# Kernel optimization log

Hardware: AMD Instinct MI355X
Metric: run time of the kernel (lower is better)

The kernel has to match this reference:

```python
"""Hybrid decoder layer with parallel head groups (Hymba-style) mixing two causal token mixers.

Each layer: pre-RMSNorm -> ONE combined input projection whose columns are partitioned into
  * head group A: MoBA block-sparse softmax attention (8 heads x 64, QK-norm, T5 relative bias,
    learned top-3 past-block choice + own causal block, gathered keys/values) with a SiLU gate path
  * head group B: gated DeltaNet (4 heads x 128, short causal depthwise conv on q/k/v, L2-normed q/k,
    per-head decay, chunked delta rule) with gated per-head RMSNorm output
Branch outputs are concatenated over head groups -> ONE output projection -> residual add.

Inputs:  x (BATCH, SEQ, D_MODEL) float32 plus learned parameters.
Output:  (BATCH, SEQ, D_MODEL).
"""
import math
import jax, jax.numpy as jnp
from jax import lax

D_MODEL = 1024
BATCH = 4
SEQ = 8192
DEPTH = 1

ATTN_HEADS = 8
ATTN_HEAD_DIM = 64
ATTN_WIDTH = ATTN_HEADS * ATTN_HEAD_DIM
MOBA_BLOCK = 256
MOBA_TOPK = 3
MOBA_Q_BLOCK = 64
REL_BUCKETS = 32
REL_MAX_DISTANCE = 128
DN_HEADS = 4
DN_HEAD_K = 128
DN_HEAD_V = 128
DN_QK_WIDTH = DN_HEADS * DN_HEAD_K
DN_V_WIDTH = DN_HEADS * DN_HEAD_V
DN_CONV_WIDTH = 4
DN_CONV_CH = 2 * DN_QK_WIDTH + DN_V_WIDTH
DN_CHUNK = 64
D_MIX = ATTN_WIDTH + DN_V_WIDTH
IN_COLS = 4 * ATTN_WIDTH + DN_CONV_CH + DN_V_WIDTH + 2 * DN_HEADS
EPS = 1e-6


def rms_norm(x, w):
    xf = x.astype(jnp.float32)
    y = xf * lax.rsqrt(jnp.mean(xf * xf, axis=-1, keepdims=True) + EPS)
    return (y * w.astype(jnp.float32)).astype(x.dtype)


def l2_norm(x):
    xf = x.astype(jnp.float32)
    return xf * lax.rsqrt(jnp.sum(xf * xf, axis=-1, keepdims=True) + EPS)


def t5_bucket(dist):
    """Unidirectional T5 bucket of distance (query_pos - key_pos >= 0)."""
    n = jnp.maximum(dist, 0)
    max_exact = REL_BUCKETS // 2
    nf = jnp.maximum(n, 1).astype(jnp.float32)
    large = max_exact + (jnp.log(nf / max_exact) / math.log(REL_MAX_DISTANCE / max_exact)
                         * (REL_BUCKETS - max_exact)).astype(jnp.int32)
    large = jnp.minimum(large, REL_BUCKETS - 1)
    return jnp.where(n < max_exact, n, large)


def causal_depthwise_conv(u, w):
    k_w, ch = w.shape
    return lax.conv_general_dilated(u, w[:, None, :], window_strides=(1,), padding=[(k_w - 1, 0)],
                                    dimension_numbers=('NWC', 'WIO', 'NWC'), feature_group_count=ch)


def moba_attention(q, k, v, rel_bias):
    """q, k, v: [B, H, S, D] (QK-normed). Each query attends to its own block (causal) plus the
    top-3 fully-past blocks scored by q . mean(k over block); selected blocks are gathered."""
    B, H, S, D = q.shape
    nb = -(-S // MOBA_BLOCK)
    s_pad = nb * MOBA_BLOCK
    padw = ((0, 0), (0, 0), (0, s_pad - S), (0, 0))
    q, k, v = jnp.pad(q, padw), jnp.pad(k, padw), jnp.pad(v, padw)
    k_blocks = k.reshape(B, H, nb, MOBA_BLOCK, D)
    v_blocks = v.reshape(B, H, nb, MOBA_BLOCK, D)
    n_gate = max(nb, MOBA_TOPK)
    k_mean = jnp.mean(k_blocks.astype(jnp.float32), axis=3)
    k_mean = jnp.pad(k_mean, ((0, 0), (0, 0), (0, n_gate - nb), (0, 0)))
    scale = D ** -0.5
    b_ix = jnp.arange(B)[:, None, None, None]
    h_ix = jnp.arange(H)[None, :, None, None]
    blk_ar = jnp.arange(MOBA_BLOCK)
    nqb = s_pad // MOBA_Q_BLOCK
    q_sweep = jnp.moveaxis(q.reshape(B, H, nqb, MOBA_Q_BLOCK, D), 2, 0)

    def one_query_block(args):
        qb, q_blk = args
        q_pos = qb * MOBA_Q_BLOCK + jnp.arange(MOBA_Q_BLOCK)
        own = (qb * MOBA_Q_BLOCK) // MOBA_BLOCK
        gate = jnp.einsum('bhqd,bhnd->bhqn', q_blk.astype(jnp.float32), k_mean)
        gate = jnp.where(jnp.arange(n_gate) < own, gate, -jnp.inf)
        _, idx = lax.top_k(gate, MOBA_TOPK)
        valid = idx < own
        idx = jnp.minimum(idx, nb - 1)
        k_sel = k_blocks[b_ix, h_ix, idx]
        v_sel = v_blocks[b_ix, h_ix, idx]
        s_sel = jnp.einsum('bhqd,bhqsjd->bhqsj', q_blk, k_sel).astype(jnp.float32) * scale
        dist_sel = q_pos[None, None, :, None, None] - (idx[..., None] * MOBA_BLOCK + blk_ar)
        s_sel = s_sel + rel_bias[t5_bucket(dist_sel), h_ix[..., None]]
        s_sel = jnp.where(valid[..., None], s_sel, -jnp.inf)
        k_own = lax.dynamic_index_in_dim(k_blocks, own, axis=2, keepdims=False)
        v_own = lax.dynamic_index_in_dim(v_blocks, own, axis=2, keepdims=False)
        dist_own = q_pos[:, None] - (own * MOBA_BLOCK + blk_ar)[None, :]
        s_own = (jnp.einsum('bhqd,bhjd->bhqj', q_blk, k_own).astype(jnp.float32) * scale
                 + jnp.moveaxis(rel_bias[t5_bucket(dist_own)], -1, 0))
        s_own = jnp.where(dist_own >= 0, s_own, -jnp.inf)
        logits = jnp.concatenate([s_own, s_sel.reshape(B, H, MOBA_Q_BLOCK, MOBA_TOPK * MOBA_BLOCK)], axis=-1)
        p = jax.nn.softmax(logits, axis=-1).astype(v.dtype)
        p_own = p[..., :MOBA_BLOCK]
        p_sel = p[..., MOBA_BLOCK:].reshape(B, H, MOBA_Q_BLOCK, MOBA_TOPK, MOBA_BLOCK)
        return (jnp.einsum('bhqj,bhjd->bhqd', p_own, v_own)
                + jnp.einsum('bhqsj,bhqsjd->bhqd', p_sel, v_sel))

    out = lax.map(one_query_block, (jnp.arange(nqb), q_sweep))
    out = jnp.moveaxis(out, 0, 2).reshape(B, H, s_pad, D)
    return out[:, :, :S]


def gated_delta_rule_chunked(q, k, v, g, beta):
    """S_t = a_t S_{t-1} (I - b_t k_t k_t^T) + b_t k_t v_t^T (state as k->v map), o_t = S_t^T q_t.
    q, k: [B,H,S,DK] L2-normed; v: [B,H,S,DV]; g: [B,H,S] log decay; beta: [B,H,S]. float32."""
    B, H, S, DK = q.shape
    DV = v.shape[-1]
    C = DN_CHUNK
    n = S // C
    q = (q * DK ** -0.5).reshape(B, H, n, C, DK)
    k = k.reshape(B, H, n, C, DK)
    v = v.reshape(B, H, n, C, DV)
    beta = beta.reshape(B, H, n, C)
    g = jnp.cumsum(g.reshape(B, H, n, C), axis=-1)
    incl = jnp.tril(jnp.ones((C, C), dtype=bool))
    strict = jnp.tril(jnp.ones((C, C), dtype=bool), k=-1)
    diff = g[..., :, None] - g[..., None, :]
    decay = jnp.where(incl, jnp.exp(jnp.where(incl, diff, 0.0)), 0.0)
    kb = k * beta[..., None]
    lmat = jnp.where(strict, jnp.einsum('bhnid,bhnjd->bhnij', kb, k) * decay, 0.0)
    amat = lmat + jnp.eye(C, dtype=jnp.float32)
    u = lax.linalg.triangular_solve(amat, v * beta[..., None], left_side=True, lower=True, unit_diagonal=True)
    w = lax.linalg.triangular_solve(amat, kb * jnp.exp(g)[..., None], left_side=True, lower=True, unit_diagonal=True)
    a_intra = jnp.einsum('bhnid,bhnjd->bhnij', q, k) * decay
    q_dec = q * jnp.exp(g)[..., None]
    k_dec = k * jnp.exp(g[..., -1:] - g)[..., None]
    g_last = jnp.exp(g[..., -1])

    def step(state, xs):
        q_i, a_i, w_i, u_i, k_i, gl_i = xs
        v_new = u_i - jnp.einsum('bhcd,bhde->bhce', w_i, state)
        o_i = jnp.einsum('bhcd,bhde->bhce', q_i, state) + jnp.einsum('bhcj,bhje->bhce', a_i, v_new)
        state = state * gl_i[..., None, None] + jnp.einsum('bhcd,bhce->bhde', k_i, v_new)
        return state, o_i

    xs = (jnp.moveaxis(q_dec, 2, 0), jnp.moveaxis(a_intra, 2, 0), jnp.moveaxis(w, 2, 0),
          jnp.moveaxis(u, 2, 0), jnp.moveaxis(k_dec, 2, 0), jnp.moveaxis(g_last, 2, 0))
    _, o = lax.scan(step, jnp.zeros((B, H, DK, DV), jnp.float32), xs)
    return jnp.moveaxis(o, 0, 2).reshape(B, H, S, DV)


def setup_inputs(seed: int = 0) -> dict:
    key = jax.random.key(seed)
    ks = jax.random.split(key, 12)
    f32 = jnp.float32
    x = jax.random.normal(ks[0], (BATCH, SEQ, D_MODEL), f32)
    rel_bias = 0.5 * jax.random.normal(ks[1], (REL_BUCKETS, ATTN_HEADS), f32)
    norm_w = 1.0 + 0.02 * jax.random.normal(ks[2], (DEPTH, D_MODEL), f32)
    w_in = jax.random.normal(ks[3], (DEPTH, D_MODEL, IN_COLS), f32) * D_MODEL ** -0.5
    q_norm_w = 1.0 + 0.02 * jax.random.normal(ks[4], (DEPTH, ATTN_HEAD_DIM), f32)
    k_norm_w = 1.0 + 0.02 * jax.random.normal(ks[5], (DEPTH, ATTN_HEAD_DIM), f32)
    conv_w = jax.random.normal(ks[6], (DEPTH, DN_CONV_WIDTH, DN_CONV_CH), f32) * DN_CONV_WIDTH ** -0.5
    a_log = jnp.log(jax.random.uniform(ks[7], (DEPTH, DN_HEADS), f32, minval=1.0, maxval=16.0))
    dt = jnp.exp(jax.random.uniform(ks[8], (DEPTH, DN_HEADS), f32,
                                    minval=math.log(1e-3), maxval=math.log(1e-1)))
    dt_bias = dt + jnp.log(-jnp.expm1(-dt))
    dn_norm_w = 1.0 + 0.02 * jax.random.normal(ks[9], (DEPTH, DN_HEAD_V), f32)
    w_out = jax.random.normal(ks[10], (DEPTH, D_MIX, D_MODEL), f32) * D_MIX ** -0.5
    return {"x": x, "rel_bias": rel_bias, "norm_w": norm_w, "w_in": w_in,
            "q_norm_w": q_norm_w, "k_norm_w": k_norm_w, "conv_w": conv_w,
            "a_log": a_log, "dt_bias": dt_bias, "dn_norm_w": dn_norm_w, "w_out": w_out}


def reference(x, rel_bias, norm_w, w_in, q_norm_w, k_norm_w, conv_w, a_log, dt_bias, dn_norm_w, w_out):
    B, S, _ = x.shape
    splits = [ATTN_WIDTH, 2 * ATTN_WIDTH, 3 * ATTN_WIDTH, 4 * ATTN_WIDTH,
              4 * ATTN_WIDTH + DN_CONV_CH, 4 * ATTN_WIDTH + DN_CONV_CH + DN_V_WIDTH,
              4 * ATTN_WIDTH + DN_CONV_CH + DN_V_WIDTH + DN_HEADS]
    for layer in range(DEPTH):
        h = rms_norm(x, norm_w[layer])
        proj = jnp.einsum('bsd,dc->bsc', h, w_in[layer])
        q_a, k_a, v_a, z_a, qkv_dn, z_dn, b_dn, a_dn = jnp.split(proj, splits, axis=-1)

        heads_a = lambda t: t.reshape(B, S, ATTN_HEADS, ATTN_HEAD_DIM).transpose(0, 2, 1, 3)
        qa = rms_norm(heads_a(q_a), q_norm_w[layer])
        ka = rms_norm(heads_a(k_a), k_norm_w[layer])
        va = heads_a(v_a)
        o_a = moba_attention(qa, ka, va, rel_bias)
        o_a = o_a.transpose(0, 2, 1, 3).reshape(B, S, ATTN_WIDTH)
        y_a = o_a * jax.nn.silu(z_a)

        qkv_dn = jax.nn.silu(causal_depthwise_conv(qkv_dn, conv_w[layer]))
        q_d, k_d, v_d = jnp.split(qkv_dn, [DN_QK_WIDTH, 2 * DN_QK_WIDTH], axis=-1)
        q_d = l2_norm(q_d.reshape(B, S, DN_HEADS, DN_HEAD_K)).transpose(0, 2, 1, 3)
        k_d = l2_norm(k_d.reshape(B, S, DN_HEADS, DN_HEAD_K)).transpose(0, 2, 1, 3)
        v_d = v_d.reshape(B, S, DN_HEADS, DN_HEAD_V).transpose(0, 2, 1, 3).astype(jnp.float32)
        beta = jax.nn.sigmoid(b_dn.astype(jnp.float32)).transpose(0, 2, 1)
        g = (-jnp.exp(a_log[layer].astype(jnp.float32))
             * jax.nn.softplus(a_dn.astype(jnp.float32) + dt_bias[layer].astype(jnp.float32))).transpose(0, 2, 1)
        o_d = gated_delta_rule_chunked(q_d, k_d, v_d, g, beta)
        o_d = o_d.transpose(0, 2, 1, 3).astype(x.dtype)
        o_d = rms_norm(o_d, dn_norm_w[layer]).reshape(B, S, DN_V_WIDTH)
        y_d = o_d * jax.nn.silu(z_dn)

        y = jnp.concatenate([y_a, y_d], axis=-1)
        x = x + jnp.einsum('bsc,cd->bsd', y, w_out[layer])
    return x
```

## Files before the change

### kernel.hip

```cpp
#include <hip/hip_runtime.h>
#include <stdint.h>
#include <math.h>
#include <cstdio>

typedef unsigned short bf16_t;
typedef short bf16x8 __attribute__((ext_vector_type(8)));
typedef float f32x4 __attribute__((ext_vector_type(4)));
typedef unsigned u32x4 __attribute__((ext_vector_type(4)));

constexpr int NB = 4, SEQ = 8192, DM = 1024, MTOK = NB * SEQ;
constexpr int AH = 8, AD = 64, AW = 512, NBLK = 32;
constexpr int DH = 4, DKH = 128, NCOL = 4104, DCONV = 1536;
constexpr float EPS = 1e-6f;
constexpr float LOG2E = 1.4426950408889634f;
constexpr float QSCALE = 0.125f * LOG2E;

constexpr size_t MiB = 1u << 20;
constexpr size_t WS_CTL = 0, CTL_BYTES = 1 * MiB;
constexpr size_t WS_KMEAN = 512 * 1024;
constexpr size_t WS_WT1 = 1 * MiB;
constexpr size_t WS_WT2 = 9 * MiB;
constexpr size_t WS_BETA = 11 * MiB;
constexpr size_t WS_GDEC = 11 * MiB + 512 * 1024;
constexpr size_t WS_QA = 12 * MiB, WS_KA = 44 * MiB, WS_VA = 76 * MiB;
// ... 1007 lines not shown
}
typedef __attribute__((address_space(3))) const char* lds_cptr;
typedef short v4i16_t __attribute__((ext_vector_type(4)));
__device__ __forceinline__ void kload8(bf16x8*kf,lds_cptr kp){
  kf[0]=*(const __attribute__((address_space(3))) bf16x8*)(kp);      kf[1]=*(const __attribute__((address_space(3))) bf16x8*)(kp+512);
  kf[2]=*(const __attribute__((address_space(3))) bf16x8*)(kp+2048); kf[3]=*(const __attribute__((address_space(3))) bf16x8*)(kp+2560);
  kf[4]=*(const __attribute__((address_space(3))) bf16x8*)(kp+4096); kf[5]=*(const __attribute__((address_space(3))) bf16x8*)(kp+4608);
  kf[6]=*(const __attribute__((address_space(3))) bf16x8*)(kp+6144); kf[7]=*(const __attribute__((address_space(3))) bf16x8*)(kp+6656);
}
__device__ __forceinline__ void kload2(bf16x8*kf,lds_cptr kp,int j){ kf[2*j]=*(const __attribute__((address_space(3))) bf16x8*)(kp+j*2048); kf[2*j+1]=*(const __attribute__((address_space(3))) bf16x8*)(kp+j*2048+512); }
__device__ __forceinline__ s16x4 vtr(lds_cptr p){ return __builtin_bit_cast(s16x4,__builtin_amdgcn_ds_read_tr16_b64_v4i16((__attribute__((address_space(3))) v4i16_t*)p)); }
__device__ __forceinline__ void pv(f32x16*o,int vb,bf16x8 pa0,bf16x8 pa1,bf16x8 pa2,bf16x8 pa3){
  #pragma unroll
  for(int d0=0;d0<2;++d0){s16x4 lo[4],hi[4];
    #pragma unroll
    for(int ks=0;ks<4;++ks){
      asm volatile("ds_read_b64_tr_b16 %0,%1 offset:%c2":"=&v"(lo[ks]):"v"(vb),"i"(d0*4096+ks*1024):"memory");
      asm volatile("ds_read_b64_tr_b16 %0,%1 offset:%c2":"=&v"(hi[ks]):"v"(vb),"i"(d0*4096+ks*1024+512):"memory");}
    asm volatile("s_waitcnt lgkmcnt(0)":::"memory");SBAR();
    #define PK(k) (bf16x8){lo[k][0],lo[k][1],lo[k][2],lo[k][3],hi[k][0],hi[k][1],hi[k][2],hi[k][3]}
    o[d0]=__builtin_amdgcn_mfma_f32_32x32x16_bf16(pa0,PK(0),o[d0],0,0,0);
    o[d0]=__builtin_amdgcn_mfma_f32_32x32x16_bf16(pa1,PK(1),o[d0],0,0,0);
    o[d0]=__builtin_amdgcn_mfma_f32_32x32x16_bf16(pa2,PK(2),o[d0],0,0,0);
    o[d0]=__builtin_amdgcn_mfma_f32_32x32x16_bf16(pa3,PK(3),o[d0],0,0,0);
    #undef PK
  }
}
__device__ __forceinline__ void bandfix(f32x16&p0,f32x16&p1,int t,int qpos,int hi,const float*tb){
  const int kb=64*t+4*hi;
  #pragma unroll
  for(int r=0;r<16;++r){ const int kv=kb+(r&3)+8*(r>>2); const int d0=qpos-kv, d1=d0-32;
    const float b0=tb[d0<0?0:(d0>127?127:d0)], b1=tb[d1<0?0:(d1>127?127:d1)];
    p0[r]=d0<0?NEGBIG:p0[r]+b0; p1[r]=d1<0?NEGBIG:p1[r]+b1; if((r&3)==3)SBAR(); }
}


__device__ __forceinline__ unsigned gate_select(const float*KMEAN,int bh,int qb,const bf16x8*qr,int r32,int hi){
  f32x16 gt=f32x16{};
  const float*km=KMEAN+((size_t)bh*32+r32)*64+hi*8;
  #pragma unroll
  for(int d0=0;d0<4;++d0){ const f32x4 ka=*(const f32x4*)(km+d0*16), kb_=*(const f32x4*)(km+d0*16+4);
    u32x4 w; w.x=cvtpk_s(ka[0],ka[1]); w.y=cvtpk_s(ka[2],ka[3]); w.z=cvtpk_s(kb_[0],kb_[1]); w.w=cvtpk_s(kb_[2],kb_[3]);
    gt=__builtin_amdgcn_mfma_f32_32x32x16_bf16(__builtin_bit_cast(bf16x8,w),qr[d0],gt,0,0,0); }
  float a1=-INFINITY,a2=-INFINITY,a3=-INFINITY;
  const int qbh=qb-4*hi;
  #pragma unroll
  for(int r=0;r<16;++r){ float x=gt[r]; if(crow(r,0)>=qbh)x=-INFINITY; gt[r]=x;
    const float t_=fminf(a1,x); a1=fmaxf(a1,x); const float u_=fminf(a2,t_); a2=fmaxf(a2,t_); a3=fmaxf(a3,u_); }
  const float b1=__shfl_xor(a1,32),b2=__shfl_xor(a2,32),b3=__shfl_xor(a3,32);
  const float th=fmaxf(fmaxf(a3,b3),fmaxf(fminf(a2,b1),fminf(a1,b2)));
  unsigned m_=0u;
  #pragma unroll
  for(int r=0;r<16;++r){ if(gt[r]>=th&&gt[r]>-INFINITY)m_|=1u<<crow(r,0); }
  m_<<=4*hi;
  return m_|(unsigned)__shfl_xor((int)m_,32);
}
__device__ __forceinline__ void route_item(int bh,int qb,const AB&A){
  const int tid=threadIdx.x; int lane=tid&63; asm volatile("":"+v"(lane));
  const int r32=lane&31,hi=lane>>5; const int wid=__builtin_amdgcn_readfirstlane(tid>>6);
  const int s=qb*QB+wid*QBLK+r32;
  const bf16*Qw=A.QA+((size_t)bh*SEQ+s)*PITCH;
  bf16x8 qr[4];
  #pragma unroll
  for(int d0=0;d0<4;++d0)qr[d0]=*reinterpret_cast<const bf16x8*>(&Qw[d0*16+hi*8]);
  const unsigned selmask=gate_select(A.KMEAN,bh,qb,qr,r32,hi);
  if(hi==0)__hip_atomic_store(A.SEL+(size_t)bh*SEQ+s,selmask,__ATOMIC_RELAXED,__HIP_MEMORY_SCOPE_AGENT);
  const unsigned rb=(qb>=1&&hi==0)?(selmask&((1u<<qb)-1u)):0u;
  if(qb>=1){
    unsigned mymask=0u;
    for(int j=0;j<qb;++j){ const unsigned bal=(unsigned)__ballot((rb>>j)&1u); if(lane==j)mymask=bal; }
    unsigned base=0u;
    if(mymask)base=__hip_atomic_fetch_add(A.CNT+((lane==qb-1)?1024:0)+bh*32+lane,(unsigned)__popc(mymask),__ATOMIC_RELAXED,__HIP_MEMORY_SCOPE_AGENT);
    unsigned rbt=rb;
    #pragma unroll
    for(int k=0;k<3;++k){
      const int jj=rbt?(__ffs((int)rbt)-1):0; const bool act=rbt!=0u; rbt&=rbt-1u;
      const unsigned mj=(unsigned)__shfl((int)mymask,jj), bj=(unsigned)__shfl((int)base,jj);
      if(act){ const unsigned pos=bj+(unsigned)__popc(mj&((1u<<r32)-1u)); const bool prev=(jj==qb-1);
        if(pos<(unsigned)(prev?PREVCAP:LISTCAP-PREVCAP)){ unsigned short*dst_=A.LIST+((size_t)bh*32+jj)*LISTCAP+(prev?LISTCAP-PREVCAP:0)+pos; const unsigned val_=(unsigned)(s|(k<<13));
          asm volatile("global_store_short %0, %1, off sc1"::"v"(dst_),"v"(val_):"memory"); } }
    }
  }
}
template<int KIND> __device__ __forceinline__ void attn_group(int bh,int j,unsigned gi,unsigned cnt,const unsigned short*list,const AB&A,char*shm){
  const int tid=threadIdx.x; int lane=tid&63; asm volatile("":"+v"(lane));
  const int r32=lane&31,hi=lane>>5; const int wid=__builtin_amdgcn_readfirstlane(tid>>6);
  const int b=bh>>3,h=bh&7;
  const unsigned lds0=(unsigned)(uintptr_t)shm;
  const float*tb=(const float*)(shm+LDS_TB);
  unsigned entry=0u; int srow;
  if(KIND<2){ const unsigned idx=32u*gi+r32; entry=list[idx<cnt?idx:0u]; srow=(int)(entry&8191u); }
  else srow=256*j+32*(int)gi+r32;
  const bf16*Qw=A.QA+((size_t)bh*SEQ+srow)*PITCH;
  const int vb0=(int)(lds0+LDS_V)+((lane>>4)&1)*32+(lane&3)*8+(4*hi+((lane&15)>>2))*64;
  const char*Kbase=shm+LDS_K; bf16x8 kf[8];
  const lds_cptr shm3=(lds_cptr)shm; const lds_cptr kp0=shm3+LDS_K+hi*1024+r32*16; const lds_cptr vp0=shm3+LDS_V+((lane>>4)&1)*32+(lane&3)*8+(4*hi+((lane&15)>>2))*64;
  constexpr int NT=4;
  bf16x8 qr[4];
  #pragma unroll
  for(int d0=0;d0<4;++d0)qr[d0]=*reinterpret_cast<const bf16x8*>(&Qw[d0*16+hi*8]);
  float l_reg=0.f;f32x16 o[2];o[0]=f32x16{};o[1]=f32x16{};
  const int qpos=srow;
  #define BANDFIX(P0,P1,t) do{ if(KIND==2||(KIND==1&&(t)>=2)){ bandfix(P0,P1,4*j+(t),qpos,hi,tb); } }while(0)
  f32x16 pA0,pA1,pB0,pB1;
  qkt(pA0,pA1,Kbase,qr,r32,hi);asm volatile("s_nop 15\n\ts_nop 7":"+v"(pA0),"+v"(pA1));BANDFIX(pA0,pA1,0);
  _Pragma("unroll") for(int r=0;r<16;++r)pA0[r]=__builtin_amdgcn_exp2f(pA0[r]);
  _Pragma("unroll") for(int r=0;r<16;++r)pA1[r]=__builtin_amdgcn_exp2f(pA1[r]);
  kload8(kf,kp0+SLOTB);
  s16x4 vlo[8],vhi[8]; u32x4 pw0,pw1,pw2,pw3;
  #define PKW(P,B) cvtpk_s(P[B],P[B+1])
  #define PAF(k) __builtin_bit_cast(bf16x8,pw##k)
  #define VFR(i) (bf16x8){vlo[i][0],vlo[i][1],vlo[i][2],vlo[i][3],vhi[i][0],vhi[i][1],vhi[i][2],vhi[i][3]}
  #define PIN(x) asm volatile("":"+v"(x))
  #define GAPA(MF,A0,A1,A2,A3,W0,W1,PW) do{ MF; sacc+=A0; sacc+=A1; sacc+=A2; sacc+=A3; PIN(sacc); W0; W1; PIN(PW); SBAR(); }while(0)
  #define EX(v) __builtin_amdgcn_exp2f(v)
  #define GAPB(MF,X,B) do{ MF; X[B]=EX(X[B]); X[B+1]=EX(X[B+1]); X[B+2]=EX(X[B+2]); X[B+3]=EX(X[B+3]); PIN(X); SBAR(); }while(0)
  #define VRD(i) do{ vlo[i]=vtr(vp_+(((i)>>2)*4096+((i)&3)*1024)); vhi[i]=vtr(vp_+(((i)>>2)*4096+((i)&3)*1024+512)); }while(0)
  #define KRD(G,jj) do{ if(G){ kload2(kf,kp0+((t_)+1)*SLOTB,jj); SBAR(); } }while(0)
  #define STEP(C0,C1,P0,P1,t,GL) do{ SBAR(); constexpr int t_=(t); \
    const lds_cptr vp_=vp0+(t_-1)*SLOTB; const f32x16 zc_=f32x16{}; \
    VRD(0); SBAR(); float sacc=(P0[0]+P0[1]); \
    GAPA(C0=__builtin_amdgcn_mfma_f32_32x32x16_bf16(kf[0],qr[0],zc_,0,0,0), P0[2],P0[3],P0[4],P0[5],     pw0[0]=PKW(P0,0), pw0[1]=PKW(P0,2), pw0); \
    VRD(4); SBAR(); GAPA(C1=__builtin_amdgcn_mfma_f32_32x32x16_bf16(kf[1],qr[0],zc_,0,0,0), P0[6],P0[7],P0[8],P0[9],     pw0[2]=PKW(P0,4), pw0[3]=PKW(P0,6), pw0); \
    VRD(1); SBAR(); GAPA(C0=__builtin_amdgcn_mfma_f32_32x32x16_bf16(kf[2],qr[1],C0,0,0,0),   P0[10],P0[11],P0[12],P0[13], pw1[0]=PKW(P0,8), pw1[1]=PKW(P0,10), pw1); \
    VRD(5); SBAR(); GAPA(C1=__builtin_amdgcn_mfma_f32_32x32x16_bf16(kf[3],qr[1],C1,0,0,0),   P0[14],P0[15],P1[0],P1[1],   pw1[2]=PKW(P0,12),pw1[3]=PKW(P0,14), pw1); \
    VRD(2); SBAR(); GAPA(C0=__builtin_amdgcn_mfma_f32_32x32x16_bf16(kf[4],qr[2],C0,0,0,0),   P1[2],P1[3],P1[4],P1[5],     pw2[0]=PKW(P1,0), pw2[1]=PKW(P1,2), pw2); \
    VRD(6); SBAR(); GAPA(C1=__builtin_amdgcn_mfma_f32_32x32x16_bf16(kf[5],qr[2],C1,0,0,0),   P1[6],P1[7],P1[8],P1[9],     pw2[2]=PKW(P1,4), pw2[3]=PKW(P1,6), pw2); \
    VRD(3); SBAR(); GAPA(C0=__builtin_amdgcn_mfma_f32_32x32x16_bf16(kf[6],qr[3],C0,0,0,0),   P1[10],P1[11],P1[12],P1[13], pw3[0]=PKW(P1,8), pw3[1]=PKW(P1,10), pw3); \
    VRD(7); SBAR(); GAPA(C1=__builtin_amdgcn_mfma_f32_32x32x16_bf16(kf[7],qr[3],C1,0,0,0),   P1[14],P1[15],0.f,0.f,       pw3[2]=PKW(P1,12),pw3[3]=PKW(P1,14), pw3); \
    l_reg+=sacc; \
    BANDFIX(C0,C1,t_); \
    SBAR(); \
    GAPB(o[0]=__builtin_amdgcn_mfma_f32_32x32x16_bf16(PAF(0),VFR(0),o[0],0,0,0), C0,0); \
    GAPB(o[1]=__builtin_amdgcn_mfma_f32_32x32x16_bf16(PAF(0),VFR(4),o[1],0,0,0), C0,4); \
    KRD(GL,0); GAPB(o[0]=__builtin_amdgcn_mfma_f32_32x32x16_bf16(PAF(1),VFR(1),o[0],0,0,0), C0,8); \
    KRD(GL,1); GAPB(o[1]=__builtin_amdgcn_mfma_f32_32x32x16_bf16(PAF(1),VFR(5),o[1],0,0,0), C0,12); \
    KRD(GL,2); GAPB(o[0]=__builtin_amdgcn_mfma_f32_32x32x16_bf16(PAF(2),VFR(2),o[0],0,0,0), C1,0); \
    KRD(GL,3); GAPB(o[1]=__builtin_amdgcn_mfma_f32_32x32x16_bf16(PAF(2),VFR(6),o[1],0,0,0), C1,4); \
    GAPB(o[0]=__builtin_amdgcn_mfma_f32_32x32x16_bf16(PAF(3),VFR(3),o[0],0,0,0), C1,8); \
    GAPB(o[1]=__builtin_amdgcn_mfma_f32_32x32x16_bf16(PAF(3),VFR(7),o[1],0,0,0), C1,12); \
    }while(0)
  STEP(pB0,pB1,pA0,pA1,1,true);
  STEP(pA0,pA1,pB0,pB1,2,true);
  STEP(pB0,pB1,pA0,pA1,3,false);
  { float sacc=pB0[0]+pB0[1]; _Pragma("unroll") for(int r=2;r<16;++r)sacc+=pB0[r]; _Pragma("unroll") for(int r=0;r<16;++r)sacc+=pB1[r]; l_reg+=sacc;
    pw0=(u32x4){PKW(pB0,0),PKW(pB0,2),PKW(pB0,4),PKW(pB0,6)};pw1=(u32x4){PKW(pB0,8),PKW(pB0,10),PKW(pB0,12),PKW(pB0,14)};pw2=(u32x4){PKW(pB1,0),PKW(pB1,2),PKW(pB1,4),PKW(pB1,6)};pw3=(u32x4){PKW(pB1,8),PKW(pB1,10),PKW(pB1,12),PKW(pB1,14)};
    SBAR(); pv(o,vb0+(NT-1)*SLOTB,PAF(0),PAF(1),PAF(2),PAF(3)); }
  #undef PKW
  #undef PAF
  #undef VFR
  #undef PIN
  #undef GAPA
  #undef GAPB
  #undef EX
  #undef VRD
  #undef KRD
  #undef STEP
  #undef BANDFIX
  l_reg+=__shfl_xor(l_reg,32);
  int lane2=threadIdx.x&63; asm volatile("":"+v"(lane2));
  const int r32e=lane2&31,hie=lane2>>5;
  float*wsr=(float*)(shm+LDS_WS)+wid*(WSW/4);
  if(KIND<2){
    if(hie==0){ wsr[r32e*8]=__builtin_amdgcn_rcpf(l_reg); wsr[r32e*8+1]=l_reg; ((unsigned*)wsr)[r32e*8+2]=entry; }
  } else {
    if(hie==0){
      const unsigned selmask=A.SEL[(size_t)bh*SEQ+srow];
      const unsigned rbits=(j>=1)?(selmask&((1u<<j)-1u)):0u; const int nr=__popc(rbits);
      const float*lp=A.LP+((size_t)bh*SEQ+srow)*3; float lk[3]; float lt=l_reg;
      #pragma unroll
      for(int k=0;k<3;++k){ const float t_=lp[k]; lk[k]=(k<nr)?t_:0.f; lt+=lk[k]; }
      const float inv=1.0f/lt;
      wsr[r32e*8]=inv; wsr[r32e*8+1]=lk[0]*inv; wsr[r32e*8+2]=lk[1]*inv; wsr[r32e*8+3]=lk[2]*inv; ((int*)wsr)[r32e*8+4]=nr;
    }
  }
  asm volatile("s_waitcnt lgkmcnt(0)":::"memory");
  float rli[16];
  #pragma unroll
  for(int r=0;r<16;++r)rli[r]=wsr[(crow(r,0)+4*hie)*8];
  { bf16*stg=(bf16*)(shm+LDS_OST)+wid*2048;
    bf16*stgw=stg+(4*hie)*64+r32e;
    #pragma unroll
    for(int r=0;r<16;++r){
      #pragma unroll
      for(int d0=0;d0<2;++d0)stgw[crow(r,0)*64+d0*32]=f2bf(o[d0][r]*rli[r]);}
    asm volatile("s_waitcnt lgkmcnt(0)":::"memory");
    #pragma unroll
    for(int i=0;i<4;++i){const int row=i*8+(lane2>>3),ch=lane2&7; const u32x4 v=*(const u32x4*)(stg+row*64+ch*8);
      if(KIND<2){
        const unsigned e_=((const unsigned*)wsr)[row*8+2]; const unsigned idx=32u*gi+row;
        if(idx<cnt){ const size_t slot=((size_t)bh*SEQ+(e_&8191u))*3+(e_>>13);
          bf16*dst=A.OP+slot*64+ch*8;
          asm volatile("global_store_dwordx4 %0, %1, off sc1\n\ts_nop 1"::"v"(dst),"v"(v):"memory");
          if(ch==0)__hip_atomic_store(A.LP+slot,wsr[row*8+1],__ATOMIC_RELAXED,__HIP_MEMORY_SCOPE_AGENT); }
      } else {
        const size_t rowg=(size_t)bh*SEQ+256*j+32*gi+row; const size_t tok=(size_t)b*SEQ+256*j+32*gi+row; const int nr=((const int*)wsr)[row*8+4];
        float a8[8];
        #pragma unroll
        for(int e=0;e<4;++e){ a8[2*e]=__uint_as_float(v[e]<<16); a8[2*e+1]=__uint_as_float(v[e]&0xffff0000u); }
        const bf16*op=A.OP+(rowg*3)*64+ch*8;
        u32x4 pk[3];
        #pragma unroll
        for(int k=0;k<3;++k) pk[k]=*(const u32x4*)(op+k*64);
        #pragma unroll
        for(int k=0;k<3;++k){ const float f=wsr[row*8+1+k]; const u32x4 p=(k<nr)?pk[k]:(u32x4){0u,0u,0u,0u};
          #pragma unroll
          for(int e=0;e<4;++e){ a8[2*e]+=f*__uint_as_float(p[e]<<16); a8[2*e+1]+=f*__uint_as_float(p[e]&0xffff0000u); } }
        const u32x4 z=*(const u32x4*)(A.ZA+tok*512+h*64+ch*8); u32x4 w;
        #pragma unroll
        for(int e=0;e<4;++e) w[e]=cvtpk_s(a8[2*e]*__uint_as_float(z[e]<<16),a8[2*e+1]*__uint_as_float(z[e]&0xffff0000u));
        *(u32x4*)(A.Y+tok*1024+h*64+ch*8)=w;
      } } }
  asm volatile("s_waitcnt lgkmcnt(0)":::"memory");
}
template<bool OWN> __device__ __forceinline__ void kv_unit(int bh,int j,const AB&A,char*shm){
  const int tid=threadIdx.x; int lane=tid&63; asm volatile("":"+v"(lane));
  const int wid=__builtin_amdgcn_readfirstlane(tid>>6); const int h=bh&7;
  const unsigned lds0=(unsigned)(uintptr_t)shm;
  const bf16*Kh=A.KA+((size_t)bh*SEQ+(size_t)j*256)*PITCH,*Vh=A.VA+((size_t)bh*SEQ+(size_t)j*256)*PITCH;
  const bf16*ksrc=Kh+(long)lane*PITCH+wid*8;
  const bf16*vsrc=Vh+(long)(16*(wid&3)+(lane>>2))*PITCH+(wid>>2)*32+(lane&3)*8;
  const unsigned kdst=lds0+LDS_K+wid*1024, vdst=lds0+LDS_V+wid*1024;
  #pragma unroll
  for(int t=0;t<NKT;++t){ glds16(ksrc+(long)t*KVBLK*PITCH,(unsigned)__builtin_amdgcn_readfirstlane(kdst+t*SLOTB)); glds16(vsrc+(long)t*KVBLK*PITCH,(unsigned)__builtin_amdgcn_readfirstlane(vdst+t*SLOTB)); }
  float*tb=(float*)(shm+LDS_TB);
  if(tid<128) tb[tid]=(A.rel_bias[t5_bucket_dev(tid)*8+h]-A.rel_bias[31*8+h])*1.4426950408889634f;
  asm volatile("s_waitcnt vmcnt(0) lgkmcnt(0)\n\ts_barrier":::"memory");
  if((A.dbg&1)||(OWN&&(A.dbg&2))||(!OWN&&(A.dbg&4))){}
  else if(OWN){ attn_group<2>(bh,j,(unsigned)wid,256u,nullptr,A,shm); }
  else {
    const unsigned short*lst=A.LIST+((size_t)bh*32+j)*LISTCAP;
    const unsigned cf=A.CNT[bh*32+j], cp=A.CNT[1024+bh*32+j];
    const unsigned nf=cf<(unsigned)(LISTCAP-PREVCAP)?cf:(unsigned)(LISTCAP-PREVCAP), np=cp<(unsigned)PREVCAP?cp:(unsigned)PREVCAP;
    const unsigned gp=(np+31u)>>5, gf=(nf+31u)>>5;
    for(unsigned gi=wid;gi<gp+gf;gi+=NW){
      if(gi<gp) attn_group<1>(bh,j,gi,np,lst+(LISTCAP-PREVCAP),A,shm);
      else attn_group<0>(bh,j,gi-gp,nf,lst,A,shm);
    }
  }
  asm volatile("s_waitcnt vmcnt(0) lgkmcnt(0)\n\ts_barrier":::"memory");
  if(!OWN&&threadIdx.x==0)__hip_atomic_fetch_add(A.qctl+512+64*(bh&7),1u,__ATOMIC_RELAXED,__HIP_MEMORY_SCOPE_AGENT);
}
__device__ __forceinline__ void moba_phase(char*lds,const AB&A){
  const int tid=threadIdx.x; volatile unsigned*uw=(volatile unsigned*)(lds+LDS_UNIT);
  const unsigned x0=xb_xcc_id()&7u; unsigned acquired=0u;
  for(unsigned qi=0;qi<8u;){
    const unsigned x=(x0+qi)&7u;
    if(tid==0){ const unsigned k=__hip_atomic_fetch_add(A.qctl+64*x,1u,__ATOMIC_RELAXED,__HIP_MEMORY_SCOPE_AGENT); uw[0]=k; }
    asm volatile("s_waitcnt vmcnt(0) lgkmcnt(0)\n\ts_barrier":::"memory");
    const unsigned k=uw[0];
    asm volatile("s_waitcnt lgkmcnt(0)\n\ts_barrier":::"memory");
    constexpr unsigned T=124u;
    if(k<T){ kv_unit<false>((int)x+8*(int)(k&3u),(int)(k>>2),A,lds); }
    else {
      const unsigned ko=k-T;
      if(ko>=128u){ ++qi; continue; }
      if(!((acquired>>x)&1u)){
        if(tid<64){ unsigned sp=0u; while(__builtin_amdgcn_readfirstlane(__hip_atomic_load(A.qctl+512+64*x,__ATOMIC_RELAXED,__HIP_MEMORY_SCOPE_AGENT))<T){ __builtin_amdgcn_s_sleep(2); if(++sp>(1u<<19))break; }
          __builtin_amdgcn_fence(__ATOMIC_ACQUIRE,"agent"); asm volatile("s_waitcnt vmcnt(0)":::"memory"); }
        asm volatile("s_waitcnt lgkmcnt(0)\n\ts_barrier":::"memory");
        acquired|=1u<<x; }
      kv_unit<true>((int)x+8*(int)(ko&3u),31-(int)(ko>>2),A,lds);
    }
  }
}
#undef SBAR
#undef WAIT_BAR
}
constexpr int CW_AQ = 16384, CW_CNT = 20480, CW_RT = 22592, CW_GQ = 22656, CW_GQ2 = 22720, CW_G1B = 22784, CW_FLAGS = 24576;
__device__ __forceinline__ void p0_phase(const Ptrs& P, LAS unsigned char* lds, int tid, int G) {
    const int lane = tid & 63, wave = tid >> 6;
    LAS float* scr = (LAS float*)lds;
    for (int it = blockIdx.x; it < 1024 + 256; it += G) {
        const bool first = it < 1024; const int r = first ? it : it - 1024; const int kb = r & 15, pb = r >> 4;
        const float* W = first ? P.w_in : P.w_out; const int ldw = first ? NCOL : DM; bf16_t* WT = first ? P.WT1 : P.WT2;
#pragma unroll 4
        for (int i = 0; i < 8; ++i) { const int kk = i * 8 + (tid >> 6), pp = tid & 63, p = pb * 64 + pp; const int c = first ? wt1_logical(p) : p;
            scr[kk * 65 + pp] = W[(size_t)(kb * 64 + kk) * ldw + c]; }
        __syncthreads();
#pragma unroll 4
        for (int i = 0; i < 8; ++i) { const int pp = i * 8 + (tid >> 6), kk = tid & 63;
            WT[(size_t)(pb * 64 + pp) * 1024 + kb * 64 + kk] = f2bf(scr[kk * 65 + pp]); }
        __syncthreads();
    }
    LAS float* w8 = (LAS float*)(lds + 32768);
    for (int i = tid; i < 1024 * 8; i += 512) w8[i] = P.w_in[(size_t)(i >> 3) * NCOL + 4096 + (i & 7)];
    __syncthreads();
    f32x4 nw[4];
#pragma unroll
    for (int j = 0; j < 4; ++j) nw[j] = ((const f32x4*)P.norm_w)[lane + 64 * j];
    const int gw = blockIdx.x * NWAVES + wave, ngw = G * NWAVES;
    for (int row = gw; row < MTOK; row += ngw) {
        const f32x4* xr = (const f32x4*)(P.x + (size_t)row * DM) + lane;
        f32x4 v[4]; float ss = 0.f;
#pragma unroll
        for (int j = 0; j < 4; ++j) { v[j] = xr[64 * j]; ss += v[j][0] * v[j][0] + v[j][1] * v[j][1] + v[j][2] * v[j][2] + v[j][3] * v[j][3]; }
        ss = wave_sum(ss);
        const float rstd = 1.0f / sqrtf(ss * (1.0f / DM) + EPS);
        float d[8];
#pragma unroll
        for (int c = 0; c < 8; ++c) d[c] = 0.f;
#pragma unroll
        for (int j = 0; j < 4; ++j) {
            f32x4 h = v[j] * rstd * nw[j];
            unsigned lo = (unsigned)f2bf(h[0]) | ((unsigned)f2bf(h[1]) << 16), hi = (unsigned)f2bf(h[2]) | ((unsigned)f2bf(h[3]) << 16);
            *(uint2*)(P.HN + (size_t)row * DM + 4 * (lane + 64 * j)) = make_uint2(lo, hi);
#pragma unroll
            for (int e = 0; e < 4; ++e) { const LAS f32x4* wr = (const LAS f32x4*)(w8 + (4 * (lane + 64 * j) + e) * 8); const f32x4 wa = wr[0], wb = wr[1];
#pragma unroll
                for (int c = 0; c < 4; ++c) { d[c] += h[e] * wa[c]; d[4 + c] += h[e] * wb[c]; } }
        }
#pragma unroll
        for (int c = 0; c < 8; ++c) d[c] = wave_sum(d[c]);
        if (lane < 4) {
            const int hh = lane; float bd = d[0], ad = d[4];
            if (hh == 1) { bd = d[1]; ad = d[5]; } else if (hh == 2) { bd = d[2]; ad = d[6]; } else if (hh == 3) { bd = d[3]; ad = d[7]; }
            const float beta = 1.0f / (1.0f + expf(-bd));
            const float z = ad + P.dt_bias[hh];
            const float sp = fmaxf(z, 0.f) + log1pf(expf(-fabsf(z)));
            const float g = -expf(P.a_log[hh]) * sp;
            const int b = row / SEQ, s = row % SEQ;
            P.BETA[(size_t)(b * DH + hh) * SEQ + s] = beta; P.GDEC[(size_t)(b * DH + hh) * SEQ + s] = g;
        }
    }
    __syncthreads();
}

struct Args { const float* in[11]; float* out; unsigned char* ws; int ph_lo, ph_hi, qoff, li; };
__global__ void __launch_bounds__(NWAVES * 64, 2) mega(Args args) {
    extern __shared__ __attribute__((aligned(16))) unsigned char lds_raw[];
    LAS unsigned char* lds = (LAS unsigned char*)lds_raw;
    const int tid = threadIdx.x, G = gridDim.x;
    void* din[11];
#pragma unroll
    for (int i = 0; i < 11; ++i) din[i] = (void*)args.in[i];
    const Ptrs P = make_ptrs(din, args.out, args.ws);
    volatile LAS unsigned* MISC = (volatile LAS unsigned*)(lds + MISC_OFF);
    for (int u = tid; u < (LDS_BYTES - LDSCTL_OFF) / 4; u += NWAVES * 64) ((LAS unsigned*)(lds + LDSCTL_OFF))[u] = 0u;
    __syncthreads();
    XcdBarrier bar = xcd_barrier_post(P.ctl + CW_BAR + args.li * XCD_BAR_WORDS, MISC + 8);
    const int lo = args.ph_lo, hi = args.ph_hi;
#define IN(k) (lo <= (k) && (k) < hi)
#define BOTH(k) (IN(k) && IN((k) + 1))
    if (IN(0)) { p0_phase(P, lds, tid, G); if (BOTH(0)) xcd_barrier(bar); }
    if (IN(1)) {
        pg8::Gemm g{P.HN, P.WT1 + (size_t)2048 * DM, MTOK, 2048, DM}; pg8::StaticOrder S; S.init(MTOK, 2048, G, (int)blockIdx.x);
        pg8::EpiProj E{P.QA, P.KA, P.VA, P.ZA, P.ZD, P.QKVD, P.KMEAN, P.qnw, P.knw, 8};
        pg8::gemm_phase<pg8::EpiProj, pg8::StaticOrder, true, true>(lds + RING_OFF, g, S, E);
        if (BOTH(1)) xcd_barrier(bar);
    }
#define GEMM1B_AND_PUBLISH() do{ \
                pg8::Gemm g{P.HN, P.WT1, MTOK, 2048, DM}; pg8::StaticOrder S; S.init(MTOK, 2048, G - 16, (int)blockIdx.x - 16); \
                pg8::EpiProj E{P.QA, P.KA, P.VA, P.ZA, P.ZD, P.QKVD, P.KMEAN, P.qnw, P.knw, 0}; \
                pg8::gemm_phase<pg8::EpiProj, pg8::StaticOrder, true, true>(lds + RING_OFF, g, S, E); \
                CBAR_ALL();                                \
                if (tid == 0) { __builtin_amdgcn_fence(__ATOMIC_RELEASE, "agent"); asm volatile("s_waitcnt vmcnt(0)" ::: "memory"); \
                    __hip_atomic_fetch_add(P.ctl + CW_G1B, 1u, __ATOMIC_RELAXED, __HIP_MEMORY_SCOPE_AGENT); } \
                CBAR_LDS(); }while(0)
    if (IN(2)) {
        const int dq = args.qoff;
        const moba::AB A{(dq >> 4) & 7, P.QA, P.KA, P.VA, P.KMEAN, P.rel_bias, P.ZA, P.Y, P.SEL, P.LIST, P.ctl + CW_CNT, P.OPART, P.LP, P.ctl + CW_AQ + (dq & ~255)};
        if (blockIdx.x < 16) {
            if (!(dq & 1)) {
#ifdef SCANDBG
                if (dq & 12) dn::scan_head<SCANDBG>((int)blockIdx.x, P.REC, P.GLB, P.dnw, P.ZD, (bf16_t*)P.out, P.ctl + CW_FLAGS, (char*)lds_raw, dq & 12); else
#endif
                dn::scan_head<0>((int)blockIdx.x, P.REC, P.GLB, P.dnw, P.ZD, (dq & 12) ? (bf16_t*)P.out : P.Y, P.ctl + CW_FLAGS, (char*)lds_raw, dq & 12); }
        } else if (!(dq & 128)) {
            volatile LAS unsigned* qw = MISC + 16;
            int pend0 = -1, pend1 = -1;
            for (;;) {
                if (tid == 0) { const unsigned k = __hip_atomic_fetch_add(P.ctl + CW_GQ, 1u, __ATOMIC_RELAXED, __HIP_MEMORY_SCOPE_AGENT); qw[0] = k; }
                CBAR_ALL();
                if (pend0 >= 0) { if (tid == 0) { __hip_atomic_store(P.ctl + CW_FLAGS + pend0, 1u, __ATOMIC_RELAXED, __HIP_MEMORY_SCOPE_AGENT); __hip_atomic_store(P.ctl + CW_FLAGS + pend1, 1u, __ATOMIC_RELAXED, __HIP_MEMORY_SCOPE_AGENT); } pend0 = -1; }
                const unsigned k = (unsigned)__builtin_amdgcn_readfirstlane((int)qw[0]);
                CBAR_LDS();
                if (k >= 1024u) break;
                const unsigned cq = 2u * k;
                pend0 = (int)(cq & 15u) * 128 + (int)(cq >> 4); pend1 = (int)((cq + 1u) & 15u) * 128 + (int)((cq + 1u) >> 4);
                dn::prep_chunk(pend0, P.QKVD, P.conv_w, P.BETA, P.GDEC, P.REC + (size_t)pend0 * dn::REC_BYTES, P.GLB, P.ctl + CW_FLAGS, lds);
                dn::prep_chunk(pend1, P.QKVD, P.conv_w, P.BETA, P.GDEC, P.REC + (size_t)pend1 * dn::REC_BYTES, P.GLB, P.ctl + CW_FLAGS, lds);
#ifdef PREP2
                dn::prep_chunk(pend0, P.QKVD, P.conv_w, P.BETA, P.GDEC, P.REC + (size_t)pend0 * dn::REC_BYTES, P.GLB, P.ctl + CW_FLAGS, lds);
                dn::prep_chunk(pend1, P.QKVD, P.conv_w, P.BETA, P.GDEC, P.REC + (size_t)pend1 * dn::REC_BYTES, P.GLB, P.ctl + CW_FLAGS, lds);
#endif
            }
            GEMM1B_AND_PUBLISH();
            if (tid < 64) { unsigned sp = 0u;
                while (__builtin_amdgcn_readfirstlane(__hip_atomic_load(P.ctl + CW_G1B, __ATOMIC_RELAXED, __HIP_MEMORY_SCOPE_AGENT)) < (unsigned)(G - 16)) { __builtin_amdgcn_s_sleep(8); if (++sp > (1u << 17)) break; }
                __builtin_amdgcn_fence(__ATOMIC_ACQUIRE, "agent"); asm volatile("s_waitcnt vmcnt(0)" ::: "memory"); }
            CBAR_LDS();
            for (;;) {
                if (tid == 0) { const unsigned k = __hip_atomic_fetch_add(P.ctl + CW_GQ2, 1u, __ATOMIC_RELAXED, __HIP_MEMORY_SCOPE_AGENT); qw[0] = k; }
                CBAR_ALL();
                const unsigned k = (unsigned)__builtin_amdgcn_readfirstlane((int)qw[0]);
                CBAR_LDS();
                if (k >= 1024u) break;
                moba::route_item((int)(k >> 5), (int)(k & 31u), A);
#ifdef ROUTE2
                { moba::AB A2 = A; A2.SEL = (unsigned*)P.LP; A2.LIST = (unsigned short*)P.OPART; A2.CNT = P.ctl + 32768; moba::route_item((int)(k >> 5), (int)(k & 31u), A2); }
#endif
                CBAR_ALL();
                if (tid == 0) __hip_atomic_fetch_add(P.ctl + CW_RT, 1u, __ATOMIC_RELAXED, __HIP_MEMORY_SCOPE_AGENT);
                CBAR_LDS();
            }
        }
        if (!(dq & 2)) {
            if (tid < 64) { unsigned sp = 0u;
                while (__builtin_amdgcn_readfirstlane(__hip_atomic_load(P.ctl + CW_RT, __ATOMIC_RELAXED, __HIP_MEMORY_SCOPE_AGENT)) < 1024u) { __builtin_amdgcn_s_sleep(8); if (++sp > (1u << 17)) break; }
                __builtin_amdgcn_fence(__ATOMIC_ACQUIRE, "agent"); asm volatile("s_waitcnt vmcnt(0)" ::: "memory"); }
            CBAR_LDS();
            moba::moba_phase((char*)lds_raw, A);
        }
        if (IN(5)) xcd_barrier(bar);
    }
    if (IN(5)) {
        pg8::Gemm g{P.Y, P.WT2, MTOK, DM, DM}; pg8::StaticOrder S; S.init(MTOK, DM, G, (int)blockIdx.x);
        pg8::EpiOut E{P.x, P.out};
        pg8::gemm_phase<pg8::EpiOut, pg8::StaticOrder, true, true>(lds + RING_OFF, g, S, E);
    }
#undef IN
#undef BOTH
}

extern "C" void kernel_launch(void* const* d_in, const int* in_sizes, int n_in, void* d_out, int out_size, void* d_ws, size_t ws_size, hipStream_t stream) {
    static int grid = 0;
    if (grid == 0) {
        if (n_in != 11 || ws_size < WS_END) { fprintf(stderr, "kernel_launch: unexpected inputs / workspace (%d, %zu)\n", n_in, ws_size); grid = -1; return; }
        int dev = 0, cus = 0;
        if (hipGetDevice(&dev) != hipSuccess || hipDeviceGetAttribute(&cus, hipDeviceAttributeMultiprocessorCount, dev) != hipSuccess) { grid = -1; return; }
        if (hipFuncSetAttribute((const void*)mega, hipFuncAttributeMaxDynamicSharedMemorySize, LDS_BYTES) != hipSuccess) { fprintf(stderr, "kernel_launch: hipFuncSetAttribute failed\n"); grid = -1; return; }
        grid = cus;
    }
    if (grid < 0) return;
    unsigned char* ws = (unsigned char*)d_ws;
    const Ptrs P = make_ptrs(d_in, d_out, ws);
    (void)hipMemsetAsync(ws + WS_CTL, 0, CTL_BYTES, stream);
    Args a{};
    for (int i = 0; i < 11; ++i) a.in[i] = (const float*)d_in[i];
    a.out = (float*)d_out; a.ws = ws;
#ifndef DUPF
#define DUPF 0
#endif
#ifndef DUPP
    a.ph_lo = 0; a.ph_hi = 6;
    hipLaunchKernelGGL(mega, dim3(grid), dim3(NWAVES * 64), LDS_BYTES, stream, a);
#else
#ifdef FIRSTF
    a.qoff = FIRSTF;
#endif
    a.ph_lo = 0; a.ph_hi = DUPP + 1;
    hipLaunchKernelGGL(mega, dim3(grid), dim3(NWAVES * 64), LDS_BYTES, stream, a);
    a.ph_lo = DUPP; a.ph_hi = DUPP + 1; a.qoff = 1024 + 128 + DUPF; a.li = 1;
    hipLaunchKernelGGL(mega, dim3(grid), dim3(NWAVES * 64), LDS_BYTES, stream, a);
    if (DUPP < 5) { a.ph_lo = DUPP + 1; a.ph_hi = 6; a.qoff = 0; a.li = 2;
    hipLaunchKernelGGL(mega, dim3(grid), dim3(NWAVES * 64), LDS_BYTES, stream, a); }
#endif
}
```

Baseline: 847.9 us.

## Prefetch next query group rows and split DeltaNet prep around GEMM1B publish

The MoBA attention loop now loads the list entry and query fragment for the next group ahead of time, so global loads overlap with the current group's compute instead of stalling at the start of each attn_group call. Separately, the DeltaNet prep work-queue loop is split in two. Blocks process items up to the halfway point, then run GEMM1B and publish it, then finish the remaining prep items, carrying over any item already claimed. This is meant to publish GEMM1B earlier so dependent waiters are unblocked sooner. The cost is extra registers held for the prefetched query fragments, which may reduce occupancy.

```diff
diff --git a/kernel.hip b/kernel.hip
--- a/kernel.hip
+++ b/kernel.hip
@@ -1113,23 +1113,17 @@
     }
   }
 }
-template<int KIND> __device__ __forceinline__ void attn_group(int bh,int j,unsigned gi,unsigned cnt,const unsigned short*list,const AB&A,char*shm){
+template<int KIND> __device__ __forceinline__ void attn_group(int bh,int j,unsigned gi,unsigned cnt,unsigned entry,const bf16x8(&qr)[4],const AB&A,char*shm){
   const int tid=threadIdx.x; int lane=tid&63; asm volatile("":"+v"(lane));
   const int r32=lane&31,hi=lane>>5; const int wid=__builtin_amdgcn_readfirstlane(tid>>6);
   const int b=bh>>3,h=bh&7;
   const unsigned lds0=(unsigned)(uintptr_t)shm;
   const float*tb=(const float*)(shm+LDS_TB);
-  unsigned entry=0u; int srow;
-  if(KIND<2){ const unsigned idx=32u*gi+r32; entry=list[idx<cnt?idx:0u]; srow=(int)(entry&8191u); }
-  else srow=256*j+32*(int)gi+r32;
-  const bf16*Qw=A.QA+((size_t)bh*SEQ+srow)*PITCH;
+  const int srow=(KIND<2)?(int)(entry&8191u):(256*j+32*(int)gi+r32);
   const int vb0=(int)(lds0+LDS_V)+((lane>>4)&1)*32+(lane&3)*8+(4*hi+((lane&15)>>2))*64;
   const char*Kbase=shm+LDS_K; bf16x8 kf[8];
   const lds_cptr shm3=(lds_cptr)shm; const lds_cptr kp0=shm3+LDS_K+hi*1024+r32*16; const lds_cptr vp0=shm3+LDS_V+((lane>>4)&1)*32+(lane&3)*8+(4*hi+((lane&15)>>2))*64;
   constexpr int NT=4;
-  bf16x8 qr[4];
-  #pragma unroll
-  for(int d0=0;d0<4;++d0)qr[d0]=*reinterpret_cast<const bf16x8*>(&Qw[d0*16+hi*8]);
   float l_reg=0.f;f32x16 o[2];o[0]=f32x16{};o[1]=f32x16{};
   const int qpos=srow;
   #define BANDFIX(P0,P1,t) do{ if(KIND==2||(KIND==1&&(t)>=2)){ bandfix(P0,P1,4*j+(t),qpos,hi,tb); } }while(0)
@@ -1257,18 +1251,33 @@
   float*tb=(float*)(shm+LDS_TB);
   if(tid<128) tb[tid]=(A.rel_bias[t5_bucket_dev(tid)*8+h]-A.rel_bias[31*8+h])*1.4426950408889634f;
   asm volatile("s_waitcnt vmcnt(0) lgkmcnt(0)\n\ts_barrier":::"memory");
+  const int r32_=lane&31,hi_=lane>>5;
+  #define LOADQ(dst,row) do{ const bf16*q_=A.QA+((size_t)bh*SEQ+(row))*PITCH+hi_*8; _Pragma("unroll") for(int d0=0;d0<4;++d0)(dst)[d0]=*reinterpret_cast<const bf16x8*>(q_+d0*16); }while(0)
   if((A.dbg&1)||(OWN&&(A.dbg&2))||(!OWN&&(A.dbg&4))){}
-  else if(OWN){ attn_group<2>(bh,j,(unsigned)wid,256u,nullptr,A,shm); }
+  else if(OWN){ bf16x8 qr[4]; LOADQ(qr,256*j+32*wid+r32_); attn_group<2>(bh,j,(unsigned)wid,256u,0u,qr,A,shm); }
   else {
     const unsigned short*lst=A.LIST+((size_t)bh*32+j)*LISTCAP;
     const unsigned cf=A.CNT[bh*32+j], cp=A.CNT[1024+bh*32+j];
     const unsigned nf=cf<(unsigned)(LISTCAP-PREVCAP)?cf:(unsigned)(LISTCAP-PREVCAP), np=cp<(unsigned)PREVCAP?cp:(unsigned)PREVCAP;
-    const unsigned gp=(np+31u)>>5, gf=(nf+31u)>>5;
-    for(unsigned gi=wid;gi<gp+gf;gi+=NW){
-      if(gi<gp) attn_group<1>(bh,j,gi,np,lst+(LISTCAP-PREVCAP),A,shm);
-      else attn_group<0>(bh,j,gi-gp,nf,lst,A,shm);
-    }
+    const unsigned gp=(np+31u)>>5, gf=(nf+31u)>>5, gt=gp+gf;
+    #define LOADE(gi_) (((gi_)<gp)?lst[(LISTCAP-PREVCAP)+((32u*(gi_)+r32_<np)?32u*(gi_)+r32_:0u)]:lst[((32u*((gi_)-gp)+r32_<nf)?32u*((gi_)-gp)+r32_:0u)])
+    unsigned gi=wid;
+    if(gi<gt){
+      unsigned e_cur=LOADE(gi); unsigned e_nxt=(gi+NW<gt)?LOADE(gi+NW):0u;
+      bf16x8 q_cur[4],q_nxt[4]; LOADQ(q_cur,e_cur&8191u);
+      for(;gi<gt;gi+=NW){
+        if(gi+NW<gt)LOADQ(q_nxt,e_nxt&8191u);
+        const unsigned e_nn=(gi+2*NW<gt)?LOADE(gi+2*NW):0u;
+        if(gi<gp) attn_group<1>(bh,j,gi,np,e_cur,q_cur,A,shm);
+        else attn_group<0>(bh,j,gi-gp,nf,e_cur,q_cur,A,shm);
+        e_cur=e_nxt; e_nxt=e_nn;
+        #pragma unroll
+        for(int d0=0;d0<4;++d0)q_cur[d0]=q_nxt[d0];
+      }
+    }
+    #undef LOADE
   }
+  #undef LOADQ
   asm volatile("s_waitcnt vmcnt(0) lgkmcnt(0)\n\ts_barrier":::"memory");
   if(!OWN&&threadIdx.x==0)__hip_atomic_fetch_add(A.qctl+512+64*(bh&7),1u,__ATOMIC_RELAXED,__HIP_MEMORY_SCOPE_AGENT);
 }
@@ -1399,24 +1408,25 @@
                 dn::scan_head<0>((int)blockIdx.x, P.REC, P.GLB, P.dnw, P.ZD, (dq & 12) ? (bf16_t*)P.out : P.Y, P.ctl + CW_FLAGS, (char*)lds_raw, dq & 12); }
         } else if (!(dq & 128)) {
             volatile LAS unsigned* qw = MISC + 16;
-            int pend0 = -1, pend1 = -1;
-            for (;;) {
-                if (tid == 0) { const unsigned k = __hip_atomic_fetch_add(P.ctl + CW_GQ, 1u, __ATOMIC_RELAXED, __HIP_MEMORY_SCOPE_AGENT); qw[0] = k; }
-                CBAR_ALL();
-                if (pend0 >= 0) { if (tid == 0) { __hip_atomic_store(P.ctl + CW_FLAGS + pend0, 1u, __ATOMIC_RELAXED, __HIP_MEMORY_SCOPE_AGENT); __hip_atomic_store(P.ctl + CW_FLAGS + pend1, 1u, __ATOMIC_RELAXED, __HIP_MEMORY_SCOPE_AGENT); } pend0 = -1; }
-                const unsigned k = (unsigned)__builtin_amdgcn_readfirstlane((int)qw[0]);
-                CBAR_LDS();
-                if (k >= 1024u) break;
-                const unsigned cq = 2u * k;
-                pend0 = (int)(cq & 15u) * 128 + (int)(cq >> 4); pend1 = (int)((cq + 1u) & 15u) * 128 + (int)((cq + 1u) >> 4);
-                dn::prep_chunk(pend0, P.QKVD, P.conv_w, P.BETA, P.GDEC, P.REC + (size_t)pend0 * dn::REC_BYTES, P.GLB, P.ctl + CW_FLAGS, lds);
-                dn::prep_chunk(pend1, P.QKVD, P.conv_w, P.BETA, P.GDEC, P.REC + (size_t)pend1 * dn::REC_BYTES, P.GLB, P.ctl + CW_FLAGS, lds);
-#ifdef PREP2
-                dn::prep_chunk(pend0, P.QKVD, P.conv_w, P.BETA, P.GDEC, P.REC + (size_t)pend0 * dn::REC_BYTES, P.GLB, P.ctl + CW_FLAGS, lds);
-                dn::prep_chunk(pend1, P.QKVD, P.conv_w, P.BETA, P.GDEC, P.REC + (size_t)pend1 * dn::REC_BYTES, P.GLB, P.ctl + CW_FLAGS, lds);
-#endif
+            int pend0 = -1, pend1 = -1, carry = -1;
+#define PREP_LOOP(LIMIT) for (;;) { \
+                if (tid == 0) { unsigned k; if (carry >= 0) k = (unsigned)carry; else k = __hip_atomic_fetch_add(P.ctl + CW_GQ, 1u, __ATOMIC_RELAXED, __HIP_MEMORY_SCOPE_AGENT); qw[0] = k; } \
+                carry = -1; \
+                CBAR_ALL(); \
+                if (pend0 >= 0) { if (tid == 0) { __hip_atomic_store(P.ctl + CW_FLAGS + pend0, 1u, __ATOMIC_RELAXED, __HIP_MEMORY_SCOPE_AGENT); __hip_atomic_store(P.ctl + CW_FLAGS + pend1, 1u, __ATOMIC_RELAXED, __HIP_MEMORY_SCOPE_AGENT); } pend0 = -1; } \
+                const unsigned k = (unsigned)__builtin_amdgcn_readfirstlane((int)qw[0]); \
+                CBAR_LDS(); \
+                if (k >= 1024u) break; \
+                if (k >= (LIMIT)) { carry = (int)k; break; } \
+                const unsigned cq = 2u * k; \
+                pend0 = (int)(cq & 15u) * 128 + (int)(cq >> 4); pend1 = (int)((cq + 1u) & 15u) * 128 + (int)((cq + 1u) >> 4); \
+                dn::prep_chunk(pend0, P.QKVD, P.conv_w, P.BETA, P.GDEC, P.REC + (size_t)pend0 * dn::REC_BYTES, P.GLB, P.ctl + CW_FLAGS, lds); \
+                dn::prep_chunk(pend1, P.QKVD, P.conv_w, P.BETA, P.GDEC, P.REC + (size_t)pend1 * dn::REC_BYTES, P.GLB, P.ctl + CW_FLAGS, lds); \
             }
+            PREP_LOOP(512u)
             GEMM1B_AND_PUBLISH();
+            PREP_LOOP(1024u)
+#undef PREP_LOOP
             if (tid < 64) { unsigned sp = 0u;
                 while (__builtin_amdgcn_readfirstlane(__hip_atomic_load(P.ctl + CW_G1B, __ATOMIC_RELAXED, __HIP_MEMORY_SCOPE_AGENT)) < (unsigned)(G - 16)) { __builtin_amdgcn_s_sleep(8); if (++sp > (1u << 17)) break; }
                 __builtin_amdgcn_fence(__ATOMIC_ACQUIRE, "agent"); asm volatile("s_waitcnt vmcnt(0)" ::: "memory"); }
```

Measured after the change: 809.6 us. 4.5% less time.
